# Kernel optimization log

Hardware: AMD Instinct MI355X
Metric: run time of the kernel (lower is better)

Reference implementation:

```python
import math
import jax, jax.numpy as jnp
from jax import lax

D_MODEL = 1024
BATCH = 8
SEQ = 2048
DEPTH = 2

GRID_W = 64
CTX_LEN = 256
N_MIXERS = 2
N_HYENA = (DEPTH + 1) // 2
N_RGLRU = DEPTH // 2
D_FF = 2816
N_MOD = 9
MACARON = 0.5
NORM_EPS = 1e-6
POS_BASE = 10000.0
HY_WIDTH = D_MODEL
HY_SHORT = 3
HY_EMB = 33
HY_BANDS = (HY_EMB - 1) // 2
HY_FILTER_HIDDEN = 64
HY_FAST_DECAY = 0.3
HY_SLOW_DECAY = 1.5
HY_DECAY_TARGET = 1e-2
RG_WIDTH = D_MODEL
RG_HEADS = 4
RG_BLOCK = RG_WIDTH // RG_HEADS
RG_CONV = 4
RG_C = 8.0


F32 = jnp.float32


def rmsnorm(x, g):
    xf = x.astype(F32)
    y = xf * lax.rsqrt(jnp.mean(xf * xf, axis=-1, keepdims=True) + NORM_EPS)
    return (y * g.astype(F32)).astype(x.dtype)


def modulate(x, shift, scale):
    return x * (1 + scale) + shift


def dwconv(u, w, b):
    K = w.shape[0]
    L = u.shape[1]
    lo = (K - 1) // 2
    hi = K - 1 - lo
    up = jnp.pad(u, ((0, 0), (lo, hi), (0, 0)))
    out = b
    for k in range(K):
        out = out + up[:, k:k + L] * w[k]
    return out


def grid_pos_embed(L):
    rows = L // GRID_W
    row = jnp.repeat(jnp.arange(rows, dtype=F32), GRID_W)
    col = jnp.tile(jnp.arange(GRID_W, dtype=F32), rows)
    quarter = D_MODEL // 4
    omega = POS_BASE ** (-jnp.arange(quarter, dtype=F32) / quarter)
    def emb(p):
        ang = p[:, None] * omega[None]
        return jnp.concatenate([jnp.sin(ang), jnp.cos(ang)], axis=-1)
    return jnp.concatenate([emb(row), emb(col)], axis=-1)


def ffn_sublayer(x, shift, scale, gate, g_pre, g_post, w1, w3, w2):
    h = modulate(rmsnorm(x, g_pre), shift, scale)
    y = (jax.nn.silu(h @ w1) * (h @ w3)) @ w2
    return x + MACARON * gate * rmsnorm(y, g_post)


def hyena_filters(L, fw0, fb0, fw1, fb1, fw2, fb2, freq, fwout):
    t = jnp.linspace(0.0, 1.0, L, dtype=F32)[:, None]
    w = 2.0 * math.pi * jnp.arange(L, dtype=F32)[:, None] / L
    f = jnp.linspace(1e-4, HY_BANDS - 1, HY_BANDS, dtype=F32)[None]
    phase = f * w
    z = jnp.concatenate([t, jnp.cos(phase), -jnp.sin(phase)], axis=-1)
    hdn = jnp.sin(freq[0] * (z @ fw0 + fb0))
    hdn = jnp.sin(freq[1] * (hdn @ fw1 + fb1))
    hdn = jnp.sin(freq[2] * (hdn @ fw2 + fb2))
    filt = (hdn @ fwout).astype(F32)
    max_decay = math.log(HY_DECAY_TARGET) / HY_FAST_DECAY
    min_decay = math.log(HY_DECAY_TARGET) / HY_SLOW_DECAY
    deltas = jnp.abs(jnp.linspace(min_decay, max_decay, HY_WIDTH, dtype=F32))
    decay = jnp.exp(-t * deltas[None])
    return filt[:, :HY_WIDTH] * decay, filt[:, HY_WIDTH:] * decay


def bidir_long_conv(u, h_fwd, h_bwd, bias):
    L = u.shape[1]
    filt_circ = jnp.concatenate([h_fwd, jnp.zeros_like(h_fwd[:1]), h_bwd[:0:-1]], axis=0)
    k_f = jnp.fft.rfft(filt_circ, n=2 * L, axis=0)
    uf = u.astype(F32)
    u_f = jnp.fft.rfft(uf, n=2 * L, axis=1)
    y = jnp.fft.irfft(u_f * k_f[None], n=2 * L, axis=1)[:, :L]
    return (y + uf * bias.astype(F32)).astype(u.dtype)


def hyena_mixer(h, w_in, b_in, conv_w, conv_b, fw0, fb0, fw1, fb1, fw2, fb2, freq, fwout,
                filt_bias, w_out, b_out):
    L = h.shape[1]
    u = dwconv(h @ w_in + b_in, conv_w, conv_b)
    x0, x1, v = jnp.split(u, 3, axis=-1)
    h_fwd, h_bwd = hyena_filters(L, fw0, fb0, fw1, fb1, fw2, fb2, freq, fwout)
    y = x0 * bidir_long_conv(x1 * v, h_fwd, h_bwd, filt_bias)
    return y @ w_out + b_out


def rglru_coeffs(xc, wa, ba, wi, bi, lam):
    B, L, R = xc.shape
    xh = xc.reshape(B, L, RG_HEADS, RG_BLOCK)
    r = jax.nn.sigmoid((jnp.einsum('blhi,hij->blhj', xh, wa).reshape(B, L, R) + ba).astype(F32))
    i = jax.nn.sigmoid((jnp.einsum('blhi,hij->blhj', xh, wi).reshape(B, L, R) + bi).astype(F32))
    log_a = -RG_C * r * jax.nn.softplus(-lam.astype(F32))
    a = jnp.exp(log_a)
    b = jnp.sqrt(-jnp.expm1(2.0 * log_a)) * i * xc.astype(F32)
    return a, b


def linear_scan(a, b, h0, reverse):
    if h0 is not None:
        first = -1 if reverse else 0
        b = b.at[:, first].add(a[:, first] * h0)
    def combine(left, right):
        a_l, b_l = left
        a_r, b_r = right
        return a_r * a_l, a_r * b_l + b_r
    _, hs = lax.associative_scan(combine, (a, b), axis=1, reverse=reverse)
    return hs


def rglru_mixer(h_c, h_l, ctx_out, w_in, b_in, conv_w, conv_b, wa, ba, wi, bi, lam, w_out, b_out):
    def project(h):
        u = h @ w_in + b_in
        gate_br, rec_br = jnp.split(u, 2, axis=-1)
        return gate_br, dwconv(rec_br, conv_w, conv_b)
    g_c, xc_c = project(h_c)
    g_l, xc_l = project(h_l)
    y_l = 0.0
    y_c = 0.0
    for d, rev in enumerate((False, True)):
        a_c, b_c = rglru_coeffs(xc_c, wa[d], ba[d], wi[d], bi[d], lam[d])
        hs_c = linear_scan(a_c, b_c, None, rev)
        h_end = hs_c[:, 0] if rev else hs_c[:, -1]
        a_l, b_l = rglru_coeffs(xc_l, wa[d], ba[d], wi[d], bi[d], lam[d])
        y_l = y_l + linear_scan(a_l, b_l, h_end, rev)
        if ctx_out:
            y_c = y_c + hs_c
    out_l = ((y_l * jax.nn.gelu(g_l)) @ w_out + b_out).astype(h_l.dtype)
    out_c = ((y_c * jax.nn.gelu(g_c)) @ w_out + b_out).astype(h_c.dtype) if ctx_out else None
    return out_l, out_c


def setup_inputs(seed: int = 0) -> dict:
    key = jax.random.key(seed)
    ks = iter(jax.random.split(key, 64))
    def nrm(shape, scale):
        return jax.random.normal(next(ks), shape, F32) * scale
    D, F, R = D_MODEL, D_FF, RG_WIDTH
    H3 = 3 * HY_WIDTH
    FO = HY_FILTER_HIDDEN
    a_init = jax.random.uniform(next(ks), (N_RGLRU, 2, R), F32, 0.9, 0.999) ** (1.0 / RG_C)
    return {
        "x": nrm((BATCH, SEQ, D), 1.0),
        "c": nrm((BATCH, D), 1.0),
        "ctx": nrm((BATCH, CTX_LEN, D), 1.0),
        "c_ctx": nrm((D,), 1.0),
        "ada_w": nrm((DEPTH, D, N_MOD * D), D ** -0.5),
        "ada_b": nrm((DEPTH, N_MOD * D), 0.01),
        "norm_g": 1.0 + nrm((DEPTH, 6, D), 0.05),
        "ffn_w1": nrm((DEPTH, 2, D, F), D ** -0.5),
        "ffn_w3": nrm((DEPTH, 2, D, F), D ** -0.5),
        "ffn_w2": nrm((DEPTH, 2, F, D), F ** -0.5),
        "hy_w_in": nrm((N_HYENA, D, H3), D ** -0.5),
        "hy_b_in": nrm((N_HYENA, H3), 0.01),
        "hy_conv_w": nrm((N_HYENA, HY_SHORT, H3), HY_SHORT ** -0.5),
        "hy_conv_b": nrm((N_HYENA, H3), 0.01),
        "hy_fw0": nrm((N_HYENA, HY_EMB, FO), HY_EMB ** -0.5),
        "hy_fb0": nrm((N_HYENA, FO), 0.1),
        "hy_fw1": nrm((N_HYENA, FO, FO), FO ** -0.5),
        "hy_fb1": nrm((N_HYENA, FO), 0.1),
        "hy_fw2": nrm((N_HYENA, FO, FO), FO ** -0.5),
        "hy_fb2": nrm((N_HYENA, FO), 0.1),
        "hy_freq": 1.0 + nrm((N_HYENA, 3, FO), 0.05),
        "hy_fwout": nrm((N_HYENA, FO, 2 * HY_WIDTH), FO ** -0.5),
        "hy_filt_bias": nrm((N_HYENA, HY_WIDTH), 1.0),
        "hy_w_out": nrm((N_HYENA, HY_WIDTH, D), HY_WIDTH ** -0.5),
        "hy_b_out": nrm((N_HYENA, D), 0.01),
        "rg_w_in": nrm((N_RGLRU, D, 2 * R), D ** -0.5),
        "rg_b_in": nrm((N_RGLRU, 2 * R), 0.01),
        "rg_conv_w": nrm((N_RGLRU, RG_CONV, R), RG_CONV ** -0.5),
        "rg_conv_b": nrm((N_RGLRU, R), 0.01),
        "rg_wa": nrm((N_RGLRU, 2, RG_HEADS, RG_BLOCK, RG_BLOCK), RG_BLOCK ** -0.5),
        "rg_ba": nrm((N_RGLRU, 2, R), 0.01),
        "rg_wi": nrm((N_RGLRU, 2, RG_HEADS, RG_BLOCK, RG_BLOCK), RG_BLOCK ** -0.5),
        "rg_bi": nrm((N_RGLRU, 2, R), 0.01),
        "rg_lam": jnp.log(a_init) - jnp.log1p(-a_init),
        "rg_w_out": nrm((N_RGLRU, R, D), R ** -0.5),
        "rg_b_out": nrm((N_RGLRU, D), 0.01),
    }


def reference(x, c, ctx, c_ctx, ada_w, ada_b, norm_g, ffn_w1, ffn_w3, ffn_w2,
              hy_w_in, hy_b_in, hy_conv_w, hy_conv_b, hy_fw0, hy_fb0, hy_fw1, hy_fb1,
              hy_fw2, hy_fb2, hy_freq, hy_fwout, hy_filt_bias, hy_w_out, hy_b_out,
              rg_w_in, rg_b_in, rg_conv_w, rg_conv_b, rg_wa, rg_ba, rg_wi, rg_bi, rg_lam,
              rg_w_out, rg_b_out):
    L = x.shape[1]
    x = x + grid_pos_embed(L).astype(x.dtype)[None]
    s = ctx
    for i in range(DEPTH):
        kind = i % N_MIXERS
        j = i // N_MIXERS
        last = i == DEPTH - 1
        ctx_out = not last
        ctx_in = ctx_out or kind == 1
        g = norm_g[i]
        mod_l = jnp.split((jax.nn.silu(c) @ ada_w[i] + ada_b[i])[:, None, :], N_MOD, axis=-1)
        x = ffn_sublayer(x, mod_l[0], mod_l[1], mod_l[2], g[0], g[1],
                         ffn_w1[i, 0], ffn_w3[i, 0], ffn_w2[i, 0])
        if ctx_in:
            mod_c = jnp.split(jax.nn.silu(c_ctx) @ ada_w[i] + ada_b[i], N_MOD, axis=-1)
            s = ffn_sublayer(s, mod_c[0], mod_c[1], mod_c[2], g[0], g[1],
                             ffn_w1[i, 0], ffn_w3[i, 0], ffn_w2[i, 0])
            h_c = modulate(rmsnorm(s, g[2]), mod_c[3], mod_c[4])
        h_l = modulate(rmsnorm(x, g[2]), mod_l[3], mod_l[4])
        if kind == 0:
            hp = (hy_w_in[j], hy_b_in[j], hy_conv_w[j], hy_conv_b[j], hy_fw0[j], hy_fb0[j],
                  hy_fw1[j], hy_fb1[j], hy_fw2[j], hy_fb2[j], hy_freq[j], hy_fwout[j],
                  hy_filt_bias[j], hy_w_out[j], hy_b_out[j])
            y_l = hyena_mixer(h_l, *hp)
            y_c = hyena_mixer(h_c, *hp) if ctx_out else None
        else:
            y_l, y_c = rglru_mixer(h_c, h_l, ctx_out, rg_w_in[j], rg_b_in[j], rg_conv_w[j],
                                   rg_conv_b[j], rg_wa[j], rg_ba[j], rg_wi[j], rg_bi[j],
                                   rg_lam[j], rg_w_out[j], rg_b_out[j])
        x = x + mod_l[5] * rmsnorm(y_l, g[3])
        x = ffn_sublayer(x, mod_l[6], mod_l[7], mod_l[8], g[4], g[5],
                         ffn_w1[i, 1], ffn_w3[i, 1], ffn_w2[i, 1])
        if ctx_out:
            s = s + mod_c[5] * rmsnorm(y_c, g[3])
            s = ffn_sublayer(s, mod_c[6], mod_c[7], mod_c[8], g[4], g[5],
                             ffn_w1[i, 1], ffn_w3[i, 1], ffn_w2[i, 1])
    return x
```

## Files before the change

kernel.hip:

```cpp
#include <hip/hip_runtime.h>
#include <hip/hip_cooperative_groups.h>
#include <cstdio>
#include <cstdint>
namespace cg = cooperative_groups;

#define LAS __attribute__((address_space(3)))
typedef unsigned short bf16_t;
typedef short bf16x8 __attribute__((ext_vector_type(8)));
typedef float f32x4 __attribute__((ext_vector_type(4)));
typedef float f32x2 __attribute__((ext_vector_type(2)));
typedef unsigned u32x4 __attribute__((ext_vector_type(4)));
typedef unsigned u32x2 __attribute__((ext_vector_type(2)));

constexpr int T_ALL = 18432, T_LAT = 16384, DM = 1024, FF = 2816, SEQ = 2048, CTXL = 256, NB = 8;
constexpr int LDS_MAIN = 131072;
constexpr int LDS_BYTES = LDS_MAIN + 16;
constexpr int NPHASE = 26;
#define REPEAT_MASK 0u
constexpr size_t OFF_XS = 0;
constexpr size_t OFF_Y = OFF_XS + 8388608;
constexpr size_t OFF_H = OFF_Y + 37748736;
constexpr size_t OFF_BIG = OFF_H + 37748736;
constexpr size_t OFF_W = OFF_BIG + 113246208;
constexpr size_t OFF_MOD = OFF_W + 42991616;
// ... 79 lines not shown
    for (int a = 0; a < 2; ++a)
#pragma unroll
        for (int b = 0; b < 2; ++b)
#pragma unroll
            for (int m = 0; m < 4; ++m)
#pragma unroll
                for (int n = 0; n < 2; ++n) acc[a][b][m][n] = (f32x4){0.f, 0.f, 0.f, 0.f};
    bf16x8 At[4][2], B0[2][2], B1[2][2];
    const char* cA = PG8_UA(cur); const char* cB = PG8_UB(cur);
    PG8_STAGE(PG8_SB(0, 0), cB, voffB); PG8_STAGE(PG8_SA(0, 0), cA, voffA); PG8_STAGE(PG8_SB(0, 1), cB + hstepB, voffB); PG8_STAGE(PG8_SA(0, 1), cA + hstepA, voffA);
    if (wr == 1) PG8_BAR;
    PG8_WAIT_V(4); PG8_BAR;
    PG8_STAGE(PG8_SB(1, 0), cB + kstep, voffB); PG8_STAGE(PG8_SA(1, 0), cA + kstep, voffA); PG8_STAGE(PG8_SB(1, 1), cB + hstepB + kstep, voffB);
    PG8_WAIT_V(6); PG8_BAR;
    for (;;) {
        const bool has_next = S.next(ui + 1, nxt);
        const char* nA = has_next ? PG8_UA(nxt) : cA; const char* nB = has_next ? PG8_UB(nxt) : cB;
        const int nt = cur.nt;
        for (int t = 0; t < nt; t += 2) {
            const bool last = (t == nt - 2);
            const char* a1 = cA + (size_t)(t + 1) * kstep;
            const char* a2 = last ? nA : cA + (size_t)(t + 2) * kstep; const char* b2 = last ? nB : cB + (size_t)(t + 2) * kstep;
            const char* a3 = a2 + kstep; const char* b3 = b2 + kstep;
            PG8_LDB(B0, 0, 0); PG8_SCHED; PG8_LDA(At, 0, 0); PG8_STAGE(PG8_SA(1, 1), a1 + hstepA, voffA);
            PG8_WAIT_L(8); PG8_BAR; PG8_WAIT_L(0); PG8_MMA(0, 0, At, B0); PG8_BAR; PG8_SCHED;
            PG8_LDB(B1, 0, 1); PG8_STAGE(PG8_SB(0, 0), b2, voffB);
            PG8_BAR; PG8_WAIT_L(0); PG8_MMA(0, 1, At, B1); PG8_BAR;
            PG8_LDA(At, 0, 1); PG8_STAGE(PG8_SA(0, 0), a2, voffA);
            PG8_BAR; PG8_WAIT_L(0); PG8_MMA(1, 0, At, B0); PG8_BAR; PG8_SCHED;
            PG8_STAGE(PG8_SB(0, 1), b2 + hstepB, voffB);
            PG8_WAIT_V(6); PG8_BAR; PG8_MMA(1, 1, At, B1); PG8_BAR;
            PG8_LDB(B0, 1, 0); PG8_SCHED; PG8_LDA(At, 1, 0); PG8_STAGE(PG8_SA(0, 1), a2 + hstepA, voffA);
            PG8_WAIT_L(8); PG8_BAR; PG8_WAIT_L(0); PG8_MMA(0, 0, At, B0); PG8_BAR; PG8_SCHED;
            PG8_LDB(B1, 1, 1); PG8_STAGE(PG8_SB(1, 0), b3, voffB);
            PG8_BAR; PG8_WAIT_L(0); PG8_MMA(0, 1, At, B1); PG8_BAR;
            PG8_LDA(At, 1, 1); PG8_STAGE(PG8_SA(1, 0), a3, voffA);
            PG8_BAR; PG8_WAIT_L(0); PG8_MMA(1, 0, At, B0); PG8_BAR; PG8_SCHED;
            PG8_STAGE(PG8_SB(1, 1), b3 + hstepB, voffB);
            PG8_WAIT_V(6); PG8_BAR; PG8_MMA(1, 1, At, B1); PG8_BAR;
        }
        E(acc, cur, wr, wc, fr, fq);
        if (!has_next) break;
#pragma unroll
        for (int a = 0; a < 2; ++a)
#pragma unroll
            for (int b = 0; b < 2; ++b)
#pragma unroll
                for (int m = 0; m < 4; ++m)
#pragma unroll
                    for (int n = 0; n < 2; ++n) acc[a][b][m][n] = (f32x4){0.f, 0.f, 0.f, 0.f};
        cur = nxt; cA = nA; cB = nB; ++ui;
    }
    PG8_WAIT_V(0);
    if (wr == 0) PG8_BAR;
    PG8_BAR;
#undef PG8_SA
#undef PG8_SB
#undef PG8_STAGE
#undef PG8_LDA
#undef PG8_LDB
#undef PG8_MMA
#undef PG8_WAIT_V
#undef PG8_WAIT_L
#undef PG8_BAR
#undef PG8_SCHED
#undef PG8_UA
#undef PG8_UB
}

struct EpiSwiglu {
    static constexpr bool PERM = true;
    bf16_t* O;
    __device__ __forceinline__ void operator()(const f32x4 (&acc)[2][2][4][2], const Unit& u, int wr, int wc, int fr, int fq) const {
        const int row0 = u.pm * BM + wr * 64 + fr, col0 = u.pn * 128 + wc * 32 + 8 * fq;
#pragma unroll
        for (int ai = 0; ai < 2; ++ai)
#pragma unroll
            for (int m = 0; m < 4; ++m) {
                bf16_t* rowp = O + (size_t)(row0 + ai * HALF + m * 16) * FF + col0;
                float v[8];
#pragma unroll
                for (int n = 0; n < 2; ++n)
#pragma unroll
                    for (int j = 0; j < 4; ++j) v[n * 4 + j] = siluf_(acc[ai][0][m][n][j]) * acc[ai][1][m][n][j];
                u32x4 w; w.x = cvt_pk_bf16(v[0], v[1]); w.y = cvt_pk_bf16(v[2], v[3]); w.z = cvt_pk_bf16(v[4], v[5]); w.w = cvt_pk_bf16(v[6], v[7]);
                *(u32x4*)rowp = w;
            }
    }
};
struct EpiBf16 {
    static constexpr bool PERM = true;
    bf16_t* O; int ldc; const float* cbias; const float* rbias; int split_cols; size_t split_stride; bf16_t* P;
    __device__ __forceinline__ void operator()(const f32x4 (&acc)[2][2][4][2], const Unit& u, int wr, int wc, int fr, int fq) const {
        const int row0 = u.pm * BM + wr * 64 + fr; int colt = u.pn * BM; bf16_t* base = O;
        const bool part = u.ks > 0;
        if (part) base = P + (size_t)(u.ks - 1) * (2048 * DM) - (size_t)T_LAT * ldc;
        if (split_cols) { const int t = colt / split_cols; base += (size_t)t * split_stride; colt -= t * split_cols; }
        const int col0 = colt + wc * 32 + 8 * fq, bcol0 = u.pn * BM + wc * 32 + 8 * fq;
        f32x4 bv[2][2];
#pragma unroll
        for (int bj = 0; bj < 2; ++bj)
#pragma unroll
            for (int n = 0; n < 2; ++n) bv[bj][n] = (cbias && !part) ? *(const f32x4*)(cbias + bcol0 + bj * HALF + 4 * n) : (f32x4){0.f, 0.f, 0.f, 0.f};
#pragma unroll
        for (int ai = 0; ai < 2; ++ai)
#pragma unroll
            for (int m = 0; m < 4; ++m) {
                const int row = row0 + ai * HALF + m * 16;
                const float rb = rbias ? rbias[row] : 0.f;
                bf16_t* rowp = base + (size_t)row * ldc + col0;
#pragma unroll
                for (int bj = 0; bj < 2; ++bj) { f32x4 v0 = acc[ai][bj][m][0] + bv[bj][0] + rb, v1 = acc[ai][bj][m][1] + bv[bj][1] + rb;
                    u32x4 w; w.x = cvt_pk_bf16(v0[0], v0[1]); w.y = cvt_pk_bf16(v0[2], v0[3]); w.z = cvt_pk_bf16(v1[0], v1[1]); w.w = cvt_pk_bf16(v1[2], v1[3]);
                    *(u32x4*)(rowp + bj * HALF) = w; }
            }
    }
};
struct EpiGate {
    static constexpr bool PERM = false;
    unsigned* GA0; unsigned* GA1; const bf16_t* XC; const float* ba; const float* bi; const float* lam;
    __device__ __forceinline__ void operator()(const f32x4 (&acc)[2][2][4][2], const Unit& u, int wr, int wc, int fr, int fq) const {
        const int row0 = u.pm * BM + wr * 64 + fr;
        const int ch0 = (u.pn >> 2) * 256 + (u.pn & 3) * 64 + wc * 16 + fq * 4;
#pragma unroll
        for (int d = 0; d < 2; ++d) {
            unsigned* GA = d ? GA1 : GA0;
#pragma unroll
            for (int ai = 0; ai < 2; ++ai)
#pragma unroll
                for (int m = 0; m < 4; ++m) {
                    const int row = row0 + ai * HALF + m * 16;
                    const f32x4 bav = *(const f32x4*)(ba + d * DM + ch0), biv = *(const f32x4*)(bi + d * DM + ch0), spv = *(const f32x4*)(lam + d * DM + ch0);
                    const u32x2 xr = *(const u32x2*)(XC + (size_t)row * DM + ch0);
                    const float xc[4] = {bf2f(xr.x & 0xffffu), bf2f(xr.x >> 16), bf2f(xr.y & 0xffffu), bf2f(xr.y >> 16)};
                    u32x4 w;
#pragma unroll
                    for (int j = 0; j < 4; ++j) {
                        const float rr = sigmoidf_(acc[ai][d][m][0][j] + bav[j]);
                        const float ii = sigmoidf_(acc[ai][d][m][1][j] + biv[j]);
                        const float la = rr * spv[j];
                        const float bb = sqrtf(fmaxf(1.0f - __expf(2.0f * la), 0.f)) * ii * xc[j];
                        w[j] = cvt_pk_bf16(la, bb);
                    }
                    *(u32x4*)(GA + (size_t)row * DM + ch0) = w;
                    asm volatile("" ::: "memory");
                }
        }
    }
};
}

__device__ __forceinline__ void convT_tile(LAS unsigned char* lds, const float* src, int N, int K, bf16_t* dst, int mode, int aux, int tile) {
    LAS float* t = (LAS float*)lds;
    const int ntn = N / 64, tk = tile / ntn, tn = tile % ntn, k0 = tk * 64, n0 = tn * 64, tid = threadIdx.x;
    {
        const int kk = tid >> 4, n4 = (tid & 15) * 4;
#pragma unroll
        for (int p = 0; p < 2; ++p) {
            const f32x4 v = *(const f32x4*)(src + (size_t)(k0 + kk + p * 32) * N + n0 + n4);
#pragma unroll
            for (int j = 0; j < 4; ++j) t[(kk + p * 32) * 65 + n4 + j] = v[j];
        }
    }
    __syncthreads();
    {
        const int n = tid >> 3, k8 = (tid & 7) * 8, ng = n0 + n;
        int row;
        if (mode == 0) row = ng;
        else if (mode == 1) row = (ng >> 7) * 256 + (ng & 127);
        else if (mode == 2) row = (ng >> 7) * 256 + 128 + (ng & 127);
        else { const int d = aux & 1, gate = (aux >> 1) & 1, h = aux >> 2; const int pn = 4 * h + (ng >> 6), q = ng & 63;
               row = 256 * pn + 128 * d + 32 * (q >> 4) + 16 * gate + (q & 15); }
        float v[8];
#pragma unroll
        for (int j = 0; j < 8; ++j) v[j] = t[(k8 + j) * 65 + n];
        u32x4 w; w.x = pack2(v[0], v[1]); w.y = pack2(v[2], v[3]); w.z = pack2(v[4], v[5]); w.w = pack2(v[6], v[7]);
        *(u32x4*)(dst + (size_t)row * K + k0 + k8) = w;
    }
    __syncthreads();
}

__device__ __forceinline__ int conv_items(PARG p, LAS unsigned char* lds, int layer, int tile) {
    bf16_t* W = (bf16_t*)(p.ws + OFF_W);
    int base = 0;
#define CONV_MAT(SRC, NN, KK, DST, MODE, AUX) { const int cnt = ((NN) / 64) * ((KK) / 64); if (tile >= base && tile < base + cnt) { convT_tile(lds, (SRC), (NN), (KK), (DST), (MODE), (AUX), tile - base); return -1; } base += cnt; }
    for (int s = 0; s < 2; ++s) {
        const size_t o = ((size_t)layer * 2 + s) * DM * FF;
        bf16_t* w13 = W + (s ? W_13_1 : W_13_0); bf16_t* w2 = W + (s ? W_2_1 : W_2_0);
        CONV_MAT(p.in[7] + o, FF, DM, w13, 1, 0)
        CONV_MAT(p.in[8] + o, FF, DM, w13, 2, 0)
        CONV_MAT(p.in[9] + o, DM, FF, w2, 0, 0)
    }
    if (layer == 0) {
        CONV_MAT(p.in[10], 3 * DM, DM, W + W_HYIN, 0, 0)
        CONV_MAT(p.in[23], DM, DM, W + W_HYOUT, 0, 0)
    } else {
        CONV_MAT(p.in[25], 2 * DM, DM, W + W_RGIN, 0, 0)
        CONV_MAT(p.in[34], DM, DM, W + W_RGOUT, 0, 0)
        for (int d = 0; d < 2; ++d) for (int h = 0; h < 4; ++h) {
            CONV_MAT(p.in[29] + ((size_t)d * 4 + h) * 65536, 256, 256, W + W_GATE, 3, d | (0 << 1) | (h << 2))
            CONV_MAT(p.in[31] + ((size_t)d * 4 + h) * 65536, 256, 256, W + W_GATE, 3, d | (1 << 1) | (h << 2))
        }
    }
#undef CONV_MAT
    return base;
}
__device__ __forceinline__ void convert_weights(PARG p, LAS unsigned char* lds, int layer) {
    const int total = conv_items(p, lds, layer, -1);
    for (int t = blockIdx.x; t < total; t += gridDim.x) conv_items(p, lds, layer, t);
}

__device__ __forceinline__ void ada_phase(PARG p, LAS unsigned char* lds) {
    LAS float* sc = (LAS float*)lds;
    LAS float* red = sc + 9 * 1024;
    const int tid = threadIdx.x;
    bool loaded = false;
    float* MOD = (float*)(p.ws + OFF_MOD);
    for (int item = blockIdx.x; item < 288; item += gridDim.x) {
        if (!loaded) {
            for (int i = tid; i < 9 * 1024; i += 512) { const float v = (i < 8192) ? p.in[1][i] : p.in[3][i - 8192]; sc[i] = siluf_(v); }
            __syncthreads(); loaded = true;
        }
        const int l = item / 144, n0 = (item % 144) * 64, kc = tid >> 6, col = tid & 63;
        const float* w = p.in[4] + (size_t)l * DM * 9216 + n0 + col;
        float a[9];
#pragma unroll
        for (int m = 0; m < 9; ++m) a[m] = 0.f;
        for (int k = kc * 128; k < kc * 128 + 128; ++k) {
            const float wv = w[(size_t)k * 9216];
#pragma unroll
            for (int m = 0; m < 9; ++m) a[m] += sc[m * 1024 + k] * wv;
        }
#pragma unroll
        for (int m = 0; m < 9; ++m) red[(kc * 9 + m) * 64 + col] = a[m];
        __syncthreads();
        for (int i = tid; i < 9 * 64; i += 512) {
            const int m = i >> 6, c2 = i & 63; float s = 0.f;
#pragma unroll
            for (int q = 0; q < 8; ++q) s += red[(q * 9 + m) * 64 + c2];
            MOD[((size_t)l * 9 + m) * 9216 + n0 + c2] = s + p.in[5][(size_t)l * 9216 + n0 + c2];
        }
        __syncthreads();
    }
    __syncthreads();
}

__device__ __forceinline__ void filter_item(PARG p, LAS unsigned char* lds, int L, int k0, bf16_t* FT, int ldq) {
    LAS float* zf = (LAS float*)lds;
    LAS float* hA = zf + 16 * 64;
    LAS float* hB = hA + 16 * 64;
    const int tid = threadIdx.x, w = tid >> 6, lane = tid & 63;
    const float* fw0 = p.in[14]; const float* fb0 = p.in[15]; const float* fw1 = p.in[16]; const float* fb1 = p.in[17];
    const float* fw2 = p.in[18]; const float* fb2 = p.in[19]; const float* freq = p.in[20]; const float* fwout = p.in[21];
#pragma unroll 1
    for (int pp = 0; pp < 2; ++pp) {
        const int pi = w * 2 + pp, k = k0 + pi;
        float f = 0.f;
        if (lane == 0) f = (float)k / (float)(L - 1);
        else if (lane < 33) {
            const int band = (lane - 1) & 15;
            const float fr = 1e-4f + (float)band * ((15.0f - 1e-4f) / 15.0f);
            const float wk = 6.283185307179586f * (float)k / (float)L;
            const float ph = fr * wk;
            f = (lane <= 16) ? cosf(ph) : -sinf(ph);
        }
        zf[pi * 64 + lane] = f;
    }
    __syncthreads();
#pragma unroll 1
    for (int pp = 0; pp < 2; ++pp) {
        const int pi = w * 2 + pp;
        float a = fb0[lane];
#pragma unroll 3
        for (int e = 0; e < 33; ++e) a += zf[pi * 64 + e] * fw0[e * 64 + lane];
        hA[pi * 64 + lane] = sinf(freq[lane] * a);
    }
    __syncthreads();
#pragma unroll 1
    for (int pp = 0; pp < 2; ++pp) {
        const int pi = w * 2 + pp;
        float a = fb1[lane];
#pragma unroll 4
        for (int e = 0; e < 64; ++e) a += hA[pi * 64 + e] * fw1[e * 64 + lane];
        hB[pi * 64 + lane] = sinf(freq[64 + lane] * a);
    }
    __syncthreads();
#pragma unroll 1
    for (int pp = 0; pp < 2; ++pp) {
        const int pi = w * 2 + pp;
        float a = fb2[lane];
#pragma unroll 4
        for (int e = 0; e < 64; ++e) a += hB[pi * 64 + e] * fw2[e * 64 + lane];
        hA[pi * 64 + lane] = sinf(freq[128 + lane] * a);
    }
    __syncthreads();
    const float min_decay = -3.0701134573253945f, max_decay = -15.350567286626973f;
#pragma unroll 1
    for (int q = 0; q < 4; ++q) {
        const int n = tid + 512 * q;
        float acc[16];
#pragma unroll
        for (int i = 0; i < 16; ++i) acc[i] = 0.f;
#pragma unroll 2
        for (int e = 0; e < 64; ++e) {
            const float wv = fwout[e * 2048 + n];
#pragma unroll
            for (int i = 0; i < 16; ++i) acc[i] += hA[i * 64 + e] * wv;
        }
        const int c = n & 1023; const bool bwd = n >= 1024;
        const float delta = fabsf(min_decay + (float)c * ((max_decay - min_decay) / 1023.0f));
        bf16_t* dst = FT + (size_t)c * ldq;
#pragma unroll
        for (int i = 0; i < 16; ++i) {
            const int k = k0 + i;
            const float tk = (float)k / (float)(L - 1);
            const float val = acc[i] * __expf(-tk * delta);
            if (!bwd) dst[(L - 1) - k] = (bf16_t)f2bf(val);
            else if (k >= 1) dst[(L - 1) + k] = (bf16_t)f2bf(val);
        }
        if (k0 == 0 && !bwd) dst[2 * L - 1] = 0;
    }
    __syncthreads();
}
__device__ __forceinline__ void filter_phase(PARG p, LAS unsigned char* lds) {
    for (int item = (int)gridDim.x - 1 - (int)blockIdx.x; item < 144; item += gridDim.x) {
        if (item < 128) filter_item(p, lds, SEQ, item * 16, (bf16_t*)(p.ws + OFF_FILT), 4096);
        else filter_item(p, lds, CTXL, (item - 128) * 16, (bf16_t*)(p.ws + OFF_FILTC), 512);
    }
}

struct EwArgs { int init; int has_h; int nrows; float coef; int lres, gate_i, gpost_i; int lh, gpre_i, shift_i, scale_i; int nks; };
__device__ __forceinline__ float* xrow_ptr(PARG p, int row) { return row < T_LAT ? p.out + (size_t)row * DM : (float*)(p.ws + OFF_XS) + (size_t)(row - T_LAT) * DM; }
__device__ __forceinline__ void ew_phase(PARG p, const EwArgs a) {
    const int lane = threadIdx.x & 63, wv = threadIdx.x >> 6;
    const float* MOD = (const float*)(p.ws + OFF_MOD);
    const float* NG = p.in[6];
    const bf16_t* Y = (const bf16_t*)(p.ws + OFF_Y);
    bf16_t* H = (bf16_t*)(p.ws + OFF_H);
    for (int row = blockIdx.x * 8 + wv; row < a.nrows; row += gridDim.x * 8) {
        const int midx = row < T_LAT ? (row >> 11) : 8;
        float* xp = xrow_ptr(p, row);
        f32x4 x[4], g[4], sh[4], scl[4];
        if (a.has_h) {
#pragma unroll
            for (int q = 0; q < 4; ++q) {
                const int col = q * 256 + lane * 4;
                g[q] = *(const f32x4*)(NG + ((size_t)a.lh * 6 + a.gpre_i) * DM + col);
                sh[q] = *(const f32x4*)(MOD + ((size_t)a.lh * 9 + midx) * 9216 + a.shift_i * DM + col);
                scl[q] = *(const f32x4*)(MOD + ((size_t)a.lh * 9 + midx) * 9216 + a.scale_i * DM + col);
            }
        }
        if (a.init) {
            if (row < T_LAT) {
                const int t = row & (SEQ - 1); const float pr = (float)(t >> 6), pc = (float)(t & 63);
#pragma unroll
                for (int q = 0; q < 4; ++q) {
                    const int col = q * 256 + lane * 4;
                    f32x4 v = *(const f32x4*)(p.in[0] + (size_t)row * DM + col);
#pragma unroll
                    for (int j = 0; j < 4; ++j) {
                        const int d = col + j, i = d & 255;
                        const float om = __expf(-(float)i * (9.210340371976184f / 256.0f));
                        const float ang = ((d < 512) ? pr : pc) * om;
                        v[j] += ((d >> 8) & 1) ? cosf(ang) : sinf(ang);
                    }
                    x[q] = v;
                }
            } else {
#pragma unroll
                for (int q = 0; q < 4; ++q) x[q] = *(const f32x4*)(p.in[2] + (size_t)(row - T_LAT) * DM + q * 256 + lane * 4);
            }
        } else {
            f32x4 y[4], gt[4], gp[4]; u32x2 yr[4]; float ss = 0.f;
#pragma unroll
            for (int q = 0; q < 4; ++q) {
                const int col = q * 256 + lane * 4;
                x[q] = *(const f32x4*)(xp + col);
                yr[q] = *(const u32x2*)(Y + (size_t)row * DM + col);
                gt[q] = *(const f32x4*)(MOD + ((size_t)a.lres * 9 + midx) * 9216 + a.gate_i * DM + col);
                gp[q] = *(const f32x4*)(NG + ((size_t)a.lres * 6 + a.gpost_i) * DM + col);
            }
#pragma unroll
            for (int q = 0; q < 4; ++q) {
                y[q] = (f32x4){bf2f(yr[q].x & 0xffffu), bf2f(yr[q].x >> 16), bf2f(yr[q].y & 0xffffu), bf2f(yr[q].y >> 16)};
                if (row >= T_LAT) for (int k = 0; k + 1 < a.nks; ++k) {
                    const u32x2 pr2 = *(const u32x2*)((const bf16_t*)(p.ws + OFF_YP) + ((size_t)k * 2048 + (row - T_LAT)) * DM + q * 256 + lane * 4);
                    y[q] = y[q] + (f32x4){bf2f(pr2.x & 0xffffu), bf2f(pr2.x >> 16), bf2f(pr2.y & 0xffffu), bf2f(pr2.y >> 16)};
                }
#pragma unroll
                for (int j = 0; j < 4; ++j) ss += y[q][j] * y[q][j];
            }
            ss = wave_sum(ss);
            const float r = a.coef * rsqrtf(ss * (1.0f / DM) + 1e-6f);
#pragma unroll
            for (int q = 0; q < 4; ++q) x[q] = x[q] + (r * gt[q]) * (y[q] * gp[q]);
        }
#pragma unroll
        for (int q = 0; q < 4; ++q) *(f32x4*)(xp + q * 256 + lane * 4) = x[q];
        if (a.has_h) {
            float ss = 0.f;
#pragma unroll
            for (int q = 0; q < 4; ++q)
#pragma unroll
                for (int j = 0; j < 4; ++j) ss += x[q][j] * x[q][j];
            ss = wave_sum(ss);
            const float r = rsqrtf(ss * (1.0f / DM) + 1e-6f);
#pragma unroll
            for (int q = 0; q < 4; ++q) {
                const int col = q * 256 + lane * 4;
                const f32x4 h = (x[q] * r) * g[q] * (scl[q] + 1.0f) + sh[q];
                u32x2 w; w.x = pack2(h[0], h[1]); w.y = pack2(h[2], h[3]);
                *(u32x2*)(H + (size_t)row * DM + col) = w;
            }
        }
    }
}

template <int L>
__device__ __forceinline__ void longconv_channel(PARG p, LAS unsigned char* lds, int c) {
    constexpr int NBLK = L / 64, NCOL = NBLK * 8, FLEN = 2 * L, CSTRIDE = FLEN * 2 + 32, ZSTRIDE = 144;
    constexpr int Z_OFF = 8 * CSTRIDE;
    constexpr int MB = (L == SEQ) ? 4 : 1, CBW = (L == SEQ) ? 2 : 1;
    static_assert(Z_OFF + NCOL * ZSTRIDE <= LDS_MAIN, "lds");
    const int tid = threadIdx.x, wid = tid >> 6, lane = tid & 63, fr = lane & 15, fq = lane >> 4;
    const int tok0 = (L == SEQ) ? 0 : T_LAT;
    const bf16_t* UT = (const bf16_t*)(p.ws + OFF_BIG);
    const bf16_t* FT = (L == SEQ) ? (const bf16_t*)(p.ws + OFF_FILT) + (size_t)c * 4096 : (const bf16_t*)(p.ws + OFF_FILTC) + (size_t)c * 512;
    bf16_t* YT = (bf16_t*)(p.ws + OFF_Y);
    const float* cw = p.in[12]; const float* cb = p.in[13];
    for (int v = tid; v < FLEN / 8; v += 512) *(LAS u32x4*)(lds + v * 16) = *(const u32x4*)(FT + v * 8);
    {
        const float w10 = cw[0 * 3072 + 1024 + c], w11 = cw[1 * 3072 + 1024 + c], w12 = cw[2 * 3072 + 1024 + c], b1 = cb[1024 + c];
        const float w20 = cw[0 * 3072 + 2048 + c], w21 = cw[1 * 3072 + 2048 + c], w22 = cw[2 * 3072 + 2048 + c], b2 = cb[2048 + c];
        const bf16_t* r1 = UT + (size_t)(1024 + c) * T_ALL + tok0; const bf16_t* r2 = UT + (size_t)(2048 + c) * T_ALL + tok0;
        for (int g = tid; g < NB * L / 8; g += 512) {
            const int b = g / (L / 8), t0 = (g % (L / 8)) * 8;
            const size_t o = (size_t)b * L + t0;
            const u32x4 a = *(const u32x4*)(r1 + o); const u32x4 bq = *(const u32x4*)(r2 + o);
            float x1[10], x2[10];
            x1[0] = t0 > 0 ? bf2f(r1[o - 1]) : 0.f; x2[0] = t0 > 0 ? bf2f(r2[o - 1]) : 0.f;
            x1[9] = t0 + 8 < L ? bf2f(r1[o + 8]) : 0.f; x2[9] = t0 + 8 < L ? bf2f(r2[o + 8]) : 0.f;
#pragma unroll
            for (int j = 0; j < 4; ++j) { x1[1 + 2 * j] = bf2f(a[j] & 0xffffu); x1[2 + 2 * j] = bf2f(a[j] >> 16); x2[1 + 2 * j] = bf2f(bq[j] & 0xffffu); x2[2 + 2 * j] = bf2f(bq[j] >> 16); }
            float z[8];
#pragma unroll
            for (int j = 0; j < 8; ++j) z[j] = (b1 + w10 * x1[j] + w11 * x1[j + 1] + w12 * x1[j + 2]) * (b2 + w20 * x2[j] + w21 * x2[j + 1] + w22 * x2[j + 2]);
            u32x4 w; w.x = pack2(z[0], z[1]); w.y = pack2(z[2], z[3]); w.z = pack2(z[4], z[5]); w.w = pack2(z[6], z[7]);
            *(LAS u32x4*)(lds + Z_OFF + ((t0 >> 6) * 8 + b) * ZSTRIDE + (t0 & 63) * 2) = w;
        }
    }
    __syncthreads();
    {
        const LAS unsigned* D = (const LAS unsigned*)lds;
        for (int v = tid; v < FLEN / 8; v += 512) {
            unsigned d[8];
#pragma unroll
            for (int i = 0; i < 8; ++i) d[i] = D[4 * v + i];
#pragma unroll
            for (int j = 1; j < 8; ++j) {
                u32x4 w;
#pragma unroll
                for (int i = 0; i < 4; ++i) w[i] = (j & 1) ? __builtin_amdgcn_alignbyte(d[i + (j + 1) / 2], d[i + (j - 1) / 2], 2) : d[i + j / 2];
                *(LAS u32x4*)(lds + j * CSTRIDE + v * 16) = w;
            }
        }
    }
    __syncthreads();
    const int mb0 = (L == SEQ) ? 0 : (wid & 3), cb0 = (L == SEQ) ? 2 * wid : (wid >> 2);
    f32x4 acc[CBW][MB];
#pragma unroll
    for (int x = 0; x < CBW; ++x)
#pragma unroll
        for (int m = 0; m < MB; ++m) acc[x][m] = (f32x4){0.f, 0.f, 0.f, 0.f};
    const int jj = (7 - fr) & 7;
    const int abase = jj * CSTRIDE + 2 * ((L - 1) - fr - jj + 8 * fq);
    const int ilo = 2 * cb0, ihi = 2 * (cb0 + CBW) - 1;
    for (int d = ilo - (NBLK - 1); d <= ihi; ++d) {
        bf16x8 af[MB][2];
#pragma unroll
        for (int m = 0; m < MB; ++m)
#pragma unroll
            for (int k = 0; k < 2; ++k) af[m][k] = *(const LAS bf16x8*)(lds + abase + 2 * (-64 * d - 16 * (mb0 + m) + 32 * k));
#pragma unroll
        for (int x = 0; x < CBW; ++x) {
            const int col = 16 * (cb0 + x) + fr, ip = (col >> 3) - d;
            const bool ok = (ip >= 0) && (ip < NBLK);
            const int colp = ok ? col - 8 * d : col;
            bf16x8 bfr[2];
#pragma unroll
            for (int k = 0; k < 2; ++k) {
                bf16x8 v = *(const LAS bf16x8*)(lds + Z_OFF + colp * ZSTRIDE + (32 * k + 8 * fq) * 2);
                if (!ok) v = (bf16x8){0, 0, 0, 0, 0, 0, 0, 0};
                bfr[k] = v;
            }
#pragma unroll
            for (int m = 0; m < MB; ++m)
#pragma unroll
                for (int k = 0; k < 2; ++k) acc[x][m] = __builtin_amdgcn_mfma_f32_16x16x32_bf16(af[m][k], bfr[k], acc[x][m], 0, 0, 0);
        }
    }
    {
        const float w00 = cw[0 * 3072 + c], w01 = cw[1 * 3072 + c], w02 = cw[2 * 3072 + c], b0 = cb[c], fbias = p.in[22][c];
        const bf16_t* r0 = UT + (size_t)c * T_ALL + tok0;
#pragma unroll
        for (int x = 0; x < CBW; ++x)
#pragma unroll
            for (int m = 0; m < MB; ++m) {
                const int col = 16 * (cb0 + x) + fr, i = col >> 3, b = col & 7, r = 16 * (mb0 + m) + 4 * fq, t = 64 * i + r;
                const size_t o = (size_t)b * L + t;
                const u32x2 xr = *(const u32x2*)(r0 + o);
                float xv[6];
                xv[0] = t > 0 ? bf2f(r0[o - 1]) : 0.f; xv[5] = t + 4 < L ? bf2f(r0[o + 4]) : 0.f;
                xv[1] = bf2f(xr.x & 0xffffu); xv[2] = bf2f(xr.x >> 16); xv[3] = bf2f(xr.y & 0xffffu); xv[4] = bf2f(xr.y >> 16);
                const u32x2 zr = *(const LAS u32x2*)(lds + Z_OFF + col * ZSTRIDE + r * 2);
                const float zv[4] = {bf2f(zr.x & 0xffffu), bf2f(zr.x >> 16), bf2f(zr.y & 0xffffu), bf2f(zr.y >> 16)};
                float o4[4];
#pragma unroll
                for (int j = 0; j < 4; ++j) o4[j] = (b0 + w00 * xv[j] + w01 * xv[j + 1] + w02 * xv[j + 2]) * (acc[x][m][j] + fbias * zv[j]);
                u32x2 w; w.x = pack2(o4[0], o4[1]); w.y = pack2(o4[2], o4[3]);
                *(u32x2*)(YT + (size_t)c * T_ALL + tok0 + o) = w;
            }
    }
    __syncthreads();
}
__device__ __forceinline__ void longconv_phase(PARG p, LAS unsigned char* lds) {
    for (int c = blockIdx.x; c < DM; c += gridDim.x) longconv_channel<SEQ>(p, lds, c);
    for (int c = blockIdx.x; c < DM; c += gridDim.x) longconv_channel<CTXL>(p, lds, c);
}

__device__ __forceinline__ void transpose_phase(PARG p, LAS unsigned char* lds) {
    const bf16_t* S = (const bf16_t*)(p.ws + OFF_Y); bf16_t* Dst = (bf16_t*)(p.ws + OFF_H);
    LAS bf16_t* t = (LAS bf16_t*)lds;
    const int tid = threadIdx.x;
    for (int item = blockIdx.x; item < 16 * (T_ALL / 64); item += gridDim.x) {
        const int c0 = (item & 15) * 64, t0 = (item >> 4) * 64;
        { const int c = tid >> 3, t8 = (tid & 7) * 8;
          *(LAS u32x4*)(t + c * 72 + t8) = *(const u32x4*)(S + (size_t)(c0 + c) * T_ALL + t0 + t8); }
        __syncthreads();
        { const int tt = tid >> 3, c8 = (tid & 7) * 8;
          unsigned v[8];
#pragma unroll
          for (int j = 0; j < 8; ++j) v[j] = t[(c8 + j) * 72 + tt];
          u32x4 w; w.x = v[0] | (v[1] << 16); w.y = v[2] | (v[3] << 16); w.z = v[4] | (v[5] << 16); w.w = v[6] | (v[7] << 16);
          *(u32x4*)(Dst + (size_t)(t0 + tt) * DM + c0 + c8) = w; }
        __syncthreads();
    }
}

__device__ __forceinline__ void rgconv_phase(PARG p) {
    const bf16_t* R = (const bf16_t*)(p.ws + OFF_BIG + 37748736); bf16_t* XC = (bf16_t*)(p.ws + OFF_H);
    const float* cw = p.in[27]; const float* cb = p.in[28];
    for (int it = blockIdx.x * 512 + threadIdx.x; it < T_ALL * 128; it += gridDim.x * 512) {
        const int row = it >> 7, c8 = (it & 127) * 8;
        int t, L;
        if (row < T_LAT) { t = row & (SEQ - 1); L = SEQ; } else { t = (row - T_LAT) & (CTXL - 1); L = CTXL; }
        float o[8];
#pragma unroll
        for (int j = 0; j < 8; ++j) o[j] = cb[c8 + j];
#pragma unroll
        for (int k = 0; k < 4; ++k) {
            const int tt = t + k - 1;
            if (tt >= 0 && tt < L) {
                const u32x4 v = *(const u32x4*)(R + (size_t)(row + k - 1) * DM + c8);
                const f32x4 w0 = *(const f32x4*)(cw + k * DM + c8), w1 = *(const f32x4*)(cw + k * DM + c8 + 4);
#pragma unroll
                for (int j = 0; j < 4; ++j) { const float lo = bf2f(v[j] & 0xffffu), hi = bf2f(v[j] >> 16);
                    o[2 * j] += lo * (j < 2 ? w0[2 * j] : w1[2 * j - 4]); o[2 * j + 1] += hi * (j < 2 ? w0[2 * j + 1] : w1[2 * j - 3]); }
            }
        }
        u32x4 w; w.x = pack2(o[0], o[1]); w.y = pack2(o[2], o[3]); w.z = pack2(o[4], o[5]); w.w = pack2(o[6], o[7]);
        *(u32x4*)(XC + (size_t)row * DM + c8) = w;
    }
}

__device__ __forceinline__ int scan_row(int dir, int b, int q) {
    if (q < CTXL) return T_LAT + b * CTXL + (dir ? (CTXL - 1 - q) : q);
    const int t = q - CTXL; return b * SEQ + (dir ? (SEQ - 1 - t) : t);
}
__device__ __forceinline__ void scan_agg_phase(PARG p) {
    const unsigned* GA0 = (const unsigned*)(p.ws + OFF_BIG + 37748736); const unsigned* GA1 = (const unsigned*)(p.ws + OFF_EXTRA);
    f32x2* AGG = (f32x2*)(p.ws + OFF_Y);
    const int lane = threadIdx.x & 63, wv = threadIdx.x >> 6;
    for (int item = blockIdx.x * 8 + wv; item < 2 * 8 * 36 * 16; item += gridDim.x * 8) {
        const int cg_ = item & 15, k = (item >> 4) % 36, b = ((item >> 4) / 36) & 7, dir = (item >> 4) / 288;
        const int ch = cg_ * 64 + lane;
        const unsigned* GA = dir ? GA1 : GA0;
        const int r0 = scan_row(dir, b, 64 * k); const int step = dir ? -1 : 1;
        float A = 1.f, Bv = 0.f;
#pragma unroll 16
        for (int s = 0; s < 64; ++s) {
            const unsigned v = GA[(size_t)(r0 + step * s) * DM + ch];
            const float a = __expf(bf2f(v & 0xffffu)), bb = bf2f(v >> 16);
            A *= a; Bv = a * Bv + bb;
        }
        AGG[(((size_t)dir * 8 + b) * 36 + k) * DM + ch] = (f32x2){A, Bv};
    }
}
__device__ __forceinline__ void scan_out_phase(PARG p) {
    const unsigned* GA0 = (const unsigned*)(p.ws + OFF_BIG + 37748736); const unsigned* GA1 = (const unsigned*)(p.ws + OFF_EXTRA);
    const f32x2* AGG = (const f32x2*)(p.ws + OFF_Y);
    const bf16_t* G = (const bf16_t*)(p.ws + OFF_BIG);
    bf16_t* H = (bf16_t*)(p.ws + OFF_H);
    const int lane = threadIdx.x & 63, wv = threadIdx.x >> 6;
    for (int item = blockIdx.x * 8 + wv; item < 8 * 32 * 16; item += gridDim.x * 8) {
        const int cg_ = item & 15, kl = (item >> 4) & 31, b = item >> 9;
        const int ch = cg_ * 64 + lane;
        float hf = 0.f, hr = 0.f;
        { const f32x2* ag = AGG + ((size_t)0 * 8 + b) * 36 * DM + ch; const int n = 4 + kl;
          for (int k = 0; k < n; ++k) { const f32x2 v = ag[(size_t)k * DM]; hf = v.x * hf + v.y; } }
        { const f32x2* ag = AGG + ((size_t)1 * 8 + b) * 36 * DM + ch; const int n = 4 + (31 - kl);
          for (int k = 0; k < n; ++k) { const f32x2 v = ag[(size_t)k * DM]; hr = v.x * hr + v.y; } }
        const int row0 = b * SEQ + kl * 64;
        float hs[64];
#pragma unroll
        for (int s = 0; s < 64; ++s) {
            const unsigned v = GA0[(size_t)(row0 + s) * DM + ch];
            hf = __expf(bf2f(v & 0xffffu)) * hf + bf2f(v >> 16); hs[s] = hf;
        }
#pragma unroll
        for (int s = 63; s >= 0; --s) {
            const unsigned v = GA1[(size_t)(row0 + s) * DM + ch];
            hr = __expf(bf2f(v & 0xffffu)) * hr + bf2f(v >> 16);
            const float g = bf2f(G[(size_t)(row0 + s) * DM + ch]);
            H[(size_t)(row0 + s) * DM + ch] = (bf16_t)f2bf((hs[s] + hr) * geluf_(g));
        }
    }
}


#define XB_TMO      128
#define XB_XCNT(j)  (256  + 64 * (j))
#define XB_XSUB(j)  (1280 + 64 * (j))
#define XB_XGEN(j)  (2304 + 64 * (j))
#define XB_TOP      3328
#define XB_TOPGEN   3392
#define XCD_BAR_WORDS 3456
#define XB_SPIN_CAP (1u << 18)
__device__ __forceinline__ unsigned xb_ld(unsigned* p)              { return __hip_atomic_load(p, __ATOMIC_RELAXED, __HIP_MEMORY_SCOPE_AGENT); }
__device__ __forceinline__ unsigned xb_add(unsigned* p, unsigned v) { return __hip_atomic_fetch_add(p, v, __ATOMIC_RELAXED, __HIP_MEMORY_SCOPE_AGENT); }
__device__ __forceinline__ unsigned xb_xcc_id() { return (unsigned)__builtin_amdgcn_s_getreg((3 << 11) | 20) & 0xFu; }
#define XB_SPIN(cond, bar) do { unsigned _sp = 0; while (cond) { __builtin_amdgcn_s_sleep(1); \
    if ((++_sp & 255u) == 0u) { if (xb_ld(&(bar)[XB_TMO])) break; if (_sp > XB_SPIN_CAP) { atomicAdd(&(bar)[XB_TMO], 1u); break; } } } } while (0)
struct XcdBarrier { unsigned* bar; unsigned x; volatile LAS unsigned* st; };
__device__ __forceinline__ XcdBarrier xcd_barrier_post(unsigned* bar, volatile LAS unsigned* st) {
    XcdBarrier b; b.bar = bar; b.x = xb_xcc_id(); b.st = st;
    if (threadIdx.x == 0) (void)xb_add(&bar[XB_XCNT(b.x)], 1u);
    return b;
}
__device__ __forceinline__ void xcd_barrier_complete(unsigned* bar, unsigned x, unsigned& nloc, unsigned& nx) {
    const unsigned G = gridDim.x * gridDim.y * gridDim.z;
    unsigned sum, cnt, mine, sp = 0u;
    for (;;) {
// ... 167 lines not shown
```

Baseline: 2.556 ms.

## Widen weight transpose tiles, batch loads, stage filter MLP weights in LDS, reuse Toeplitz fragments

```diff
diff --git a/kernel.hip b/kernel.hip
--- a/kernel.hip
+++ b/kernel.hip
@@ -255,19 +255,21 @@
 
 __device__ __forceinline__ void convT_tile(LAS unsigned char* lds, const float* src, int N, int K, bf16_t* dst, int mode, int aux, int tile) {
     LAS float* t = (LAS float*)lds;
-    const int ntn = N / 64, tk = tile / ntn, tn = tile % ntn, k0 = tk * 64, n0 = tn * 64, tid = threadIdx.x;
+    const int ntn = N / 256, tk = tile / ntn, tn = tile % ntn, k0 = tk * 64, n0 = tn * 256, tid = threadIdx.x;
     {
-        const int kk = tid >> 4, n4 = (tid & 15) * 4;
-#pragma unroll
-        for (int p = 0; p < 2; ++p) {
-            const f32x4 v = *(const f32x4*)(src + (size_t)(k0 + kk + p * 32) * N + n0 + n4);
-#pragma unroll
-            for (int j = 0; j < 4; ++j) t[(kk + p * 32) * 65 + n4 + j] = v[j];
-        }
-    }
-    __syncthreads();
-    {
-        const int n = tid >> 3, k8 = (tid & 7) * 8, ng = n0 + n;
+        const int kk = tid >> 6, n4 = (tid & 63) * 4;
+        f32x4 v[8];
+#pragma unroll
+        for (int i = 0; i < 8; ++i) v[i] = *(const f32x4*)(src + (size_t)(k0 + kk + 8 * i) * N + n0 + n4);
+#pragma unroll
+        for (int i = 0; i < 8; ++i)
+#pragma unroll
+            for (int j = 0; j < 4; ++j) t[(kk + 8 * i) * 257 + n4 + j] = v[i][j];
+    }
+    __syncthreads();
+#pragma unroll
+    for (int i = 0; i < 4; ++i) {
+        const int pi = tid + 512 * i, n = pi >> 3, k8 = (pi & 7) * 8, ng = n0 + n;
         int row;
         if (mode == 0) row = ng;
         else if (mode == 1) row = (ng >> 7) * 256 + (ng & 127);
@@ -276,7 +278,7 @@
                row = 256 * pn + 128 * d + 32 * (q >> 4) + 16 * gate + (q & 15); }
         float v[8];
 #pragma unroll
-        for (int j = 0; j < 8; ++j) v[j] = t[(k8 + j) * 65 + n];
+        for (int j = 0; j < 8; ++j) v[j] = t[(k8 + j) * 257 + n];
         u32x4 w; w.x = pack2(v[0], v[1]); w.y = pack2(v[2], v[3]); w.z = pack2(v[4], v[5]); w.w = pack2(v[6], v[7]);
         *(u32x4*)(dst + (size_t)row * K + k0 + k8) = w;
     }
@@ -286,7 +288,7 @@
 __device__ __forceinline__ int conv_items(PARG p, LAS unsigned char* lds, int layer, int tile) {
     bf16_t* W = (bf16_t*)(p.ws + OFF_W);
     int base = 0;
-#define CONV_MAT(SRC, NN, KK, DST, MODE, AUX) { const int cnt = ((NN) / 64) * ((KK) / 64); if (tile >= base && tile < base + cnt) { convT_tile(lds, (SRC), (NN), (KK), (DST), (MODE), (AUX), tile - base); return -1; } base += cnt; }
+#define CONV_MAT(SRC, NN, KK, DST, MODE, AUX) { const int cnt = ((NN) / 256) * ((KK) / 64); if (tile >= base && tile < base + cnt) { convT_tile(lds, (SRC), (NN), (KK), (DST), (MODE), (AUX), tile - base); return -1; } base += cnt; }
     for (int s = 0; s < 2; ++s) {
         const size_t o = ((size_t)layer * 2 + s) * DM * FF;
         bf16_t* w13 = W + (s ? W_13_1 : W_13_0); bf16_t* w2 = W + (s ? W_2_1 : W_2_0);
@@ -329,10 +331,15 @@
         float a[9];
 #pragma unroll
         for (int m = 0; m < 9; ++m) a[m] = 0.f;
-        for (int k = kc * 128; k < kc * 128 + 128; ++k) {
-            const float wv = w[(size_t)k * 9216];
-#pragma unroll
-            for (int m = 0; m < 9; ++m) a[m] += sc[m * 1024 + k] * wv;
+#pragma unroll 1
+        for (int k0 = kc * 128; k0 < kc * 128 + 128; k0 += 32) {
+            float wv[32];
+#pragma unroll
+            for (int i = 0; i < 32; ++i) wv[i] = w[(size_t)(k0 + i) * 9216];
+#pragma unroll
+            for (int i = 0; i < 32; ++i)
+#pragma unroll
+                for (int m = 0; m < 9; ++m) a[m] += sc[m * 1024 + k0 + i] * wv[i];
         }
 #pragma unroll
         for (int m = 0; m < 9; ++m) red[(kc * 9 + m) * 64 + col] = a[m];
@@ -352,9 +359,13 @@
     LAS float* zf = (LAS float*)lds;
     LAS float* hA = zf + 16 * 64;
     LAS float* hB = hA + 16 * 64;
+    LAS float* W0 = hB + 16 * 64;
+    LAS float* W1 = W0 + 33 * 64;
+    LAS float* W2 = W1 + 64 * 64;
     const int tid = threadIdx.x, w = tid >> 6, lane = tid & 63;
-    const float* fw0 = p.in[14]; const float* fb0 = p.in[15]; const float* fw1 = p.in[16]; const float* fb1 = p.in[17];
-    const float* fw2 = p.in[18]; const float* fb2 = p.in[19]; const float* freq = p.in[20]; const float* fwout = p.in[21];
+    const float* fb0 = p.in[15]; const float* fb1 = p.in[17]; const float* fb2 = p.in[19]; const float* freq = p.in[20]; const float* fwout = p.in[21];
+    for (int i = tid; i < 33 * 64; i += 512) W0[i] = p.in[14][i];
+    for (int i = tid; i < 64 * 64; i += 512) { W1[i] = p.in[16][i]; W2[i] = p.in[18][i]; }
 #pragma unroll 1
     for (int pp = 0; pp < 2; ++pp) {
         const int pi = w * 2 + pp, k = k0 + pi;
@@ -370,31 +381,29 @@
         zf[pi * 64 + lane] = f;
     }
     __syncthreads();
-#pragma unroll 1
-    for (int pp = 0; pp < 2; ++pp) {
-        const int pi = w * 2 + pp;
-        float a = fb0[lane];
-#pragma unroll 3
-        for (int e = 0; e < 33; ++e) a += zf[pi * 64 + e] * fw0[e * 64 + lane];
-        hA[pi * 64 + lane] = sinf(freq[lane] * a);
-    }
-    __syncthreads();
-#pragma unroll 1
-    for (int pp = 0; pp < 2; ++pp) {
-        const int pi = w * 2 + pp;
-        float a = fb1[lane];
-#pragma unroll 4
-        for (int e = 0; e < 64; ++e) a += hA[pi * 64 + e] * fw1[e * 64 + lane];
-        hB[pi * 64 + lane] = sinf(freq[64 + lane] * a);
-    }
-    __syncthreads();
-#pragma unroll 1
-    for (int pp = 0; pp < 2; ++pp) {
-        const int pi = w * 2 + pp;
-        float a = fb2[lane];
-#pragma unroll 4
-        for (int e = 0; e < 64; ++e) a += hB[pi * 64 + e] * fw2[e * 64 + lane];
-        hA[pi * 64 + lane] = sinf(freq[128 + lane] * a);
+    {
+        const float b0 = fb0[lane], f0 = freq[lane];
+        float a0 = b0, a1 = b0;
+#pragma unroll 11
+        for (int e = 0; e < 33; ++e) { const float wv = W0[e * 64 + lane]; a0 += zf[(w * 2) * 64 + e] * wv; a1 += zf[(w * 2 + 1) * 64 + e] * wv; }
+        hA[(w * 2) * 64 + lane] = sinf(f0 * a0); hA[(w * 2 + 1) * 64 + lane] = sinf(f0 * a1);
+    }
+    __syncthreads();
+    {
+        const float b0 = fb1[lane], f0 = freq[64 + lane];
+        float a0 = b0, a1 = b0;
+#pragma unroll 16
+        for (int e = 0; e < 64; ++e) { const float wv = W1[e * 64 + lane]; a0 += hA[(w * 2) * 64 + e] * wv; a1 += hA[(w * 2 + 1) * 64 + e] * wv; }
+        hB[(w * 2) * 64 + lane] = sinf(f0 * a0); hB[(w * 2 + 1) * 64 + lane] = sinf(f0 * a1);
+    }
+    __syncthreads();
+    {
+        const float b0 = fb2[lane], f0 = freq[128 + lane];
+        float a0 = b0, a1 = b0;
+#pragma unroll 16
+        for (int e = 0; e < 64; ++e) { const float wv = W2[e * 64 + lane]; a0 += hB[(w * 2) * 64 + e] * wv; a1 += hB[(w * 2 + 1) * 64 + e] * wv; }
+        __syncthreads();
+        hA[(w * 2) * 64 + lane] = sinf(f0 * a0); hA[(w * 2 + 1) * 64 + lane] = sinf(f0 * a1);
     }
     __syncthreads();
     const float min_decay = -3.0701134573253945f, max_decay = -15.350567286626973f;
@@ -404,11 +413,15 @@
         float acc[16];
 #pragma unroll
         for (int i = 0; i < 16; ++i) acc[i] = 0.f;
-#pragma unroll 2
-        for (int e = 0; e < 64; ++e) {
-            const float wv = fwout[e * 2048 + n];
-#pragma unroll
-            for (int i = 0; i < 16; ++i) acc[i] += hA[i * 64 + e] * wv;
+#pragma unroll 1
+        for (int e0 = 0; e0 < 64; e0 += 32) {
+            float wv[32];
+#pragma unroll
+            for (int e = 0; e < 32; ++e) wv[e] = fwout[(e0 + e) * 2048 + n];
+#pragma unroll
+            for (int e = 0; e < 32; ++e)
+#pragma unroll
+                for (int i = 0; i < 16; ++i) acc[i] += hA[i * 64 + e0 + e] * wv[e];
         }
         const int c = n & 1023; const bool bwd = n >= 1024;
         const float delta = fabsf(min_decay + (float)c * ((max_decay - min_decay) / 1023.0f));
@@ -578,6 +591,33 @@
     const int jj = (7 - fr) & 7;
     const int abase = jj * CSTRIDE + 2 * ((L - 1) - fr - jj + 8 * fq);
     const int ilo = 2 * cb0, ihi = 2 * (cb0 + CBW) - 1;
+    if constexpr (L == SEQ) {
+        const int col = 16 * cb0 + fr, ib = col >> 3;
+        auto getB = [&](int dd, bf16x8 (&o)[2]) {
+            const int ip = ib - dd; const bool ok = (ip >= 0) && (ip < NBLK); const int colp = ok ? col - 8 * dd : col;
+#pragma unroll
+            for (int k = 0; k < 2; ++k) { bf16x8 v = *(const LAS bf16x8*)(lds + Z_OFF + colp * ZSTRIDE + (32 * k + 8 * fq) * 2); if (!ok) v = (bf16x8){0, 0, 0, 0, 0, 0, 0, 0}; o[k] = v; }
+        };
+        const int d0 = ilo - (NBLK - 1);
+        bf16x8 F[6], h0[2], h1[2], bn[2];
+        getB(d0 - 2, h0); getB(d0 - 1, h1);
+        F[4] = *(const LAS bf16x8*)(lds + abase - 32 * (4 * d0 - 2)); F[5] = *(const LAS bf16x8*)(lds + abase - 32 * (4 * d0 - 1));
+#pragma unroll 2
+        for (int d = d0; d <= ihi; ++d) {
+            F[0] = F[4]; F[1] = F[5];
+#pragma unroll
+            for (int i = 2; i < 6; ++i) F[i] = *(const LAS bf16x8*)(lds + abase - 32 * (4 * d - 2 + i));
+            getB(d, bn);
+#pragma unroll
+            for (int m = 0; m < 4; ++m) {
+                acc[0][m] = __builtin_amdgcn_mfma_f32_16x16x32_bf16(F[m + 2], bn[0], acc[0][m], 0, 0, 0);
+                acc[0][m] = __builtin_amdgcn_mfma_f32_16x16x32_bf16(F[m], bn[1], acc[0][m], 0, 0, 0);
+                acc[1][m] = __builtin_amdgcn_mfma_f32_16x16x32_bf16(F[m + 2], h0[0], acc[1][m], 0, 0, 0);
+                acc[1][m] = __builtin_amdgcn_mfma_f32_16x16x32_bf16(F[m], h0[1], acc[1][m], 0, 0, 0);
+            }
+            h0[0] = h1[0]; h0[1] = h1[1]; h1[0] = bn[0]; h1[1] = bn[1];
+        }
+    } else {
     for (int d = ilo - (NBLK - 1); d <= ihi; ++d) {
         bf16x8 af[MB][2];
 #pragma unroll
@@ -601,6 +641,7 @@
 #pragma unroll
                 for (int k = 0; k < 2; ++k) acc[x][m] = __builtin_amdgcn_mfma_f32_16x16x32_bf16(af[m][k], bfr[k], acc[x][m], 0, 0, 0);
         }
+    }
     }
     {
         const float w00 = cw[0 * 3072 + c], w01 = cw[1 * 3072 + c], w02 = cw[2 * 3072 + c], b0 = cb[c], fbias = p.in[22][c];
```

Result: faster. 2.482 ms (-2.9%).
